# Kernel optimization log

Measured on AMD Instinct MI355X. Metric: run time of the kernel, lower is better.

## Reference

```python
"""One inference step of a single-layer hybrid decoder trunk: a Griffin-style parallel-branch mixer block
with sandwich RMSNorm and adaLN conditioning, run on a prompt group and a sample group that share weights.

Branches (all read the same normalised, conditioned input h):
  A: chunked causal gMLP spatial gating, u * (tril(W_s) v_norm + b), 8 channel groups x 128 ch, chunks of 128.
  B: causal dilated sliding-window attention (LongNet mixture). Pattern g in (128,1),(512,4),(2048,16) uses
     8 heads of dim 64. Head slot j of each pattern attends the positions at distances 0, d, 2d, ..., window,
     with keys gathered by stride. The three slot-j outputs are combined, weighted by their softmax
     denominators. NoPE.
Each branch is gated by SiLU(own gate path), projected to D_MODEL, merged by per-channel sigmoid gates from h,
then passed through one output projection.

Inputs:
  x_prompt (BATCH, SEQ, D_MODEL), x_sample (DEC_BATCH, DEC_SEQ, D_MODEL)
  cache_kv_w128  (DEPTH, DEC_BATCH, min(128, PAST_LEN), 2, 8, 64)   last K/V rows of pattern (128,1)
  cache_kv_w512  (DEPTH, DEC_BATCH, min(512, PAST_LEN), 2, 8, 64)   pattern (512,4)
  cache_kv_w2048 (DEPTH, DEC_BATCH, min(2048, PAST_LEN), 2, 8, 64)  pattern (2048,16)
  c_prompt (BATCH, D_MODEL), c_sample (DEC_BATCH, D_MODEL), then the weights.
Outputs (tuple):
  y_prompt (BATCH, SEQ, D_MODEL), y_sample (DEC_BATCH, DEC_SEQ, D_MODEL),
  kv_w128_prompt (DEPTH, BATCH, min(128,SEQ), 2, 8, 64), kv_w512_prompt (DEPTH, BATCH, min(512,SEQ), 2, 8, 64),
  kv_w2048_prompt (DEPTH, BATCH, min(2048,SEQ), 2, 8, 64),
  kv_w128_sample (DEPTH, DEC_BATCH, DEC_SEQ, 2, 8, 64), kv_w512_sample (same), kv_w2048_sample (same),
  v_chunk_sample (DEPTH, DEC_BATCH, DEC_SEQ, 1024): normalised v rows of the newly opened gMLP chunk.
"""
import jax, jax.numpy as jnp
from jax import lax
import numpy as np

D_MODEL = 1024
BATCH = 8
SEQ = 2048
DEPTH = 1
DEC_BATCH = 32
DEC_SEQ = 8
PAST_LEN = 16384

CHUNK = 128
A_WIDTH = D_MODEL
A_GROUPS = 8
A_GROUP_DIM = A_WIDTH // A_GROUPS
HEAD_DIM = 64
B_SLOTS = 8
DILATED_PAIRS = ((128, 1), (512, 4), (2048, 16))
N_GROUPS_B = len(DILATED_PAIRS)
B_QKV = N_GROUPS_B * B_SLOTS * HEAD_DIM
B_OUT = B_SLOTS * HEAD_DIM
N_BRANCH = 2
IN_SIZES = (A_WIDTH, A_WIDTH, A_WIDTH, B_QKV, B_QKV, B_QKV, B_OUT, N_BRANCH * D_MODEL)
D_IN = sum(IN_SIZES)
SPLIT_IDX = tuple(int(i) for i in np.cumsum(IN_SIZES)[:-1])
EPS = 1e-6
NEG = -1e30


def _rmsnorm(x, g):
    x32 = x.astype(jnp.float32)
    y = x32 * lax.rsqrt(jnp.mean(x32 * x32, axis=-1, keepdims=True) + EPS)
    return (y * g.astype(jnp.float32)).astype(x.dtype)


def _layernorm(x, g, b):
    x32 = x.astype(jnp.float32)
    mu = jnp.mean(x32, axis=-1, keepdims=True)
    var = jnp.mean(jnp.square(x32 - mu), axis=-1, keepdims=True)
    y = (x32 - mu) * lax.rsqrt(var + EPS)
    return (y * g.astype(jnp.float32) + b.astype(jnp.float32)).astype(x.dtype)


def _dilated_prompt(q, k, v, window, dilation):
    """Causal dilated window attention over a full sequence.
    q, k, v: (B, S, H, Dh). Positions t = m*d + r are split into d strided subsequences. In each one the
    pattern becomes a causal band of n_back = window/d previous keys plus self. This band is computed with
    blocks of n_back queries attending their own block and the previous one.
    Returns unnormalised acc (B,S,H,Dh), running max m (B,S,H), denominator l (B,S,H)."""
    b, s, h, dh = q.shape
    n_back = window // dilation
    blk = n_back
    L = s // dilation
    nb = -(-L // blk)
    lp = nb * blk

    def to_phase(a):
        return a.reshape(b, L, dilation, h, dh).transpose(0, 2, 1, 3, 4)

    qp = jnp.pad(to_phase(q), ((0, 0), (0, 0), (0, lp - L), (0, 0), (0, 0)))
    pad_kv = ((0, 0), (0, 0), (blk, lp - L), (0, 0), (0, 0))
    kp = jnp.pad(to_phase(k), pad_kv)
    vp = jnp.pad(to_phase(v), pad_kv)

    def two_blocks(a):
        prev = a[:, :, :lp].reshape(b, dilation, nb, blk, h, dh)
        cur = a[:, :, blk:].reshape(b, dilation, nb, blk, h, dh)
        return jnp.concatenate([prev, cur], axis=3)

    kb, vb = two_blocks(kp), two_blocks(vp)
    qb = qp.reshape(b, dilation, nb, blk, h, dh)
    scores = jnp.einsum("bdnqhc,bdnkhc->bdnhqk", qb, kb).astype(jnp.float32) * (HEAD_DIM ** -0.5)
    qi = np.arange(lp).reshape(nb, blk, 1)
    ki = (np.arange(nb)[:, None, None] - 1) * blk + np.arange(2 * blk)[None, None, :]
    dist = qi - ki
    mask = (dist >= 0) & (dist <= n_back) & (ki >= 0)
    scores = jnp.where(mask[None, None, :, None], scores, NEG)
    m = jnp.max(scores, axis=-1)
    p = jnp.exp(scores - m[..., None])
    l = jnp.sum(p, axis=-1)
    acc = jnp.einsum("bdnhqk,bdnkhc->bdnqhc", p, vb.astype(jnp.float32))
    acc = acc.reshape(b, dilation, lp, h, dh)[:, :, :L].transpose(0, 2, 1, 3, 4).reshape(b, s, h, dh)

    def stat_back(a):
        a = a.transpose(0, 1, 2, 4, 3).reshape(b, dilation, lp, h)[:, :, :L]
        return a.transpose(0, 2, 1, 3).reshape(b, s, h)

    return acc, stat_back(m), stat_back(l)


def _dilated_sample(q, k, v, kv_cache, window, dilation):
    """New tokens read the window buffer plus themselves. Keys are gathered by stride.
    q, k, v: (Bd, T, H, Dh); kv_cache: (Bd, Lw, 2, H, Dh)."""
    lw = kv_cache.shape[1]
    t = q.shape[1]
    n_keys = window // dilation + 1
    k_all = jnp.concatenate([kv_cache[:, :, 0], k], axis=1)
    v_all = jnp.concatenate([kv_cache[:, :, 1], v], axis=1)
    idx = lw + np.arange(t)[:, None] - dilation * np.arange(n_keys)[None, :]
    valid = idx >= 0
    idx = np.maximum(idx, 0)
    kg = k_all[:, idx]
    vg = v_all[:, idx]
    scores = jnp.einsum("bthc,btkhc->bthk", q, kg).astype(jnp.float32) * (HEAD_DIM ** -0.5)
    scores = jnp.where(valid[None, :, None, :], scores, NEG)
    m = jnp.max(scores, axis=-1)
    p = jnp.exp(scores - m[..., None])
    l = jnp.sum(p, axis=-1)
    acc = jnp.einsum("bthk,btkhc->bthc", p, vg.astype(jnp.float32))
    return acc, m, l


def _layer(x, c, kv_caches, w_cond, b_cond, g_pre, w_in, ln_v_g, ln_v_b,
           w_spatial, b_spatial, w_proj_a, w_proj_b, w_out, g_post):
    bsz, s, _ = x.shape
    mod = jax.nn.silu(c) @ w_cond + b_cond
    shift, scale, gate = jnp.split(mod, 3, axis=-1)
    h = _rmsnorm(x, g_pre) * (1 + scale[:, None, :]) + shift[:, None, :]
    proj = h @ w_in
    u_a, v_a, z_a, q, k, v, z_b, gate_logits = jnp.split(proj, SPLIT_IDX, axis=-1)

    v_n = _layernorm(v_a, ln_v_g, ln_v_b)
    causal = np.tril(np.ones((CHUNK, CHUNK), dtype=bool))
    w_sp = jnp.where(causal[None], w_spatial, 0)
    if kv_caches is None:
        vg = v_n.reshape(bsz, s // CHUNK, CHUNK, A_GROUPS, A_GROUP_DIM)
        zs = jnp.einsum("gts,bnsgc->bntgc", w_sp, vg) + b_spatial.T[None, None, :, :, None]
    else:
        vg = v_n.reshape(bsz, s, A_GROUPS, A_GROUP_DIM)
        zs = jnp.einsum("gts,bsgc->btgc", w_sp[:, :s, :s], vg) + b_spatial[:, :s].T[None, :, :, None]
    y_a = u_a * zs.reshape(bsz, s, A_WIDTH) * jax.nn.silu(z_a)

    q = q.reshape(bsz, s, N_GROUPS_B, B_SLOTS, HEAD_DIM)
    k = k.reshape(bsz, s, N_GROUPS_B, B_SLOTS, HEAD_DIM)
    v = v.reshape(bsz, s, N_GROUPS_B, B_SLOTS, HEAD_DIM)
    accs, ms, ls, kv_rows = [], [], [], []
    for gi, (window, dilation) in enumerate(DILATED_PAIRS):
        qg, kg, vg_ = q[:, :, gi], k[:, :, gi], v[:, :, gi]
        if kv_caches is None:
            acc, m, l = _dilated_prompt(qg, kg, vg_, window, dilation)
            kv_rows.append(jnp.stack([kg, vg_], axis=2)[:, s - min(window, s):])
        else:
            acc, m, l = _dilated_sample(qg, kg, vg_, kv_caches[gi], window, dilation)
            kv_rows.append(jnp.stack([kg, vg_], axis=2))
        accs.append(acc)
        ms.append(m)
        ls.append(l)
    ms = jnp.stack(ms)
    m_all = jnp.max(ms, axis=0)
    wts = jnp.exp(ms - m_all)
    den = jnp.sum(wts * jnp.stack(ls), axis=0)
    attn = jnp.sum(wts[..., None] * jnp.stack(accs), axis=0) / den[..., None]
    y_b = attn.reshape(bsz, s, B_OUT).astype(x.dtype) * jax.nn.silu(z_b)

    g_a, g_b = jnp.split(jax.nn.sigmoid(gate_logits), 2, axis=-1)
    merged = g_a * (y_a @ w_proj_a) + g_b * (y_b @ w_proj_b)
    out = merged @ w_out
    x_new = x + gate[:, None, :] * _rmsnorm(out, g_post)
    return x_new, kv_rows, v_n


def setup_inputs(seed: int = 0) -> dict:
    key = jax.random.key(seed)
    ks = jax.random.split(key, 24)
    f32 = jnp.float32

    def nrm(k_, shape, scale=1.0):
        return jax.random.normal(k_, shape, f32) * scale

    def cache_shape(window):
        return (DEPTH, DEC_BATCH, min(window, PAST_LEN), 2, B_SLOTS, HEAD_DIM)

    return {
        "x_prompt": nrm(ks[0], (BATCH, SEQ, D_MODEL)),
        "x_sample": nrm(ks[1], (DEC_BATCH, DEC_SEQ, D_MODEL)),
        "cache_kv_w128": nrm(ks[2], cache_shape(DILATED_PAIRS[0][0])),
        "cache_kv_w512": nrm(ks[3], cache_shape(DILATED_PAIRS[1][0])),
        "cache_kv_w2048": nrm(ks[4], cache_shape(DILATED_PAIRS[2][0])),
        "c_prompt": nrm(ks[5], (BATCH, D_MODEL)),
        "c_sample": nrm(ks[6], (DEC_BATCH, D_MODEL)),
        "w_cond": nrm(ks[7], (DEPTH, D_MODEL, 3 * D_MODEL), D_MODEL ** -0.5),
        "b_cond": nrm(ks[8], (DEPTH, 3 * D_MODEL), 0.02),
        "g_pre": 1.0 + nrm(ks[9], (DEPTH, D_MODEL), 0.02),
        "w_in": nrm(ks[10], (DEPTH, D_MODEL, D_IN), D_MODEL ** -0.5),
        "ln_v_g": 1.0 + nrm(ks[11], (DEPTH, A_WIDTH), 0.02),
        "ln_v_b": nrm(ks[12], (DEPTH, A_WIDTH), 0.02),
        "w_spatial": nrm(ks[13], (DEPTH, A_GROUPS, CHUNK, CHUNK), CHUNK ** -0.5),
        "b_spatial": 1.0 + nrm(ks[14], (DEPTH, A_GROUPS, CHUNK), 0.02),
        "w_proj_a": nrm(ks[15], (DEPTH, A_WIDTH, D_MODEL), A_WIDTH ** -0.5),
        "w_proj_b": nrm(ks[16], (DEPTH, B_OUT, D_MODEL), B_OUT ** -0.5),
        "w_out": nrm(ks[17], (DEPTH, D_MODEL, D_MODEL), D_MODEL ** -0.5),
        "g_post": 1.0 + nrm(ks[18], (DEPTH, D_MODEL), 0.02),
    }


def reference(x_prompt, x_sample, cache_kv_w128, cache_kv_w512, cache_kv_w2048, c_prompt, c_sample,
              w_cond, b_cond, g_pre, w_in, ln_v_g, ln_v_b, w_spatial, b_spatial,
              w_proj_a, w_proj_b, w_out, g_post):
    caches = (cache_kv_w128, cache_kv_w512, cache_kv_w2048)
    y_p, y_s = x_prompt, x_sample
    kv_p = [[] for _ in DILATED_PAIRS]
    kv_s = [[] for _ in DILATED_PAIRS]
    v_rows = []
    for layer in range(DEPTH):
        params = (w_cond[layer], b_cond[layer], g_pre[layer], w_in[layer], ln_v_g[layer], ln_v_b[layer],
                  w_spatial[layer], b_spatial[layer], w_proj_a[layer], w_proj_b[layer], w_out[layer],
                  g_post[layer])
        y_p, rows_p, _ = _layer(y_p, c_prompt, None, *params)
        layer_caches = (caches[0][layer], caches[1][layer], caches[2][layer])
        y_s, rows_s, v_n_s = _layer(y_s, c_sample, layer_caches, *params)
        for gi in range(N_GROUPS_B):
            kv_p[gi].append(rows_p[gi])
            kv_s[gi].append(rows_s[gi])
        v_rows.append(v_n_s)
    return (y_p, y_s,
            jnp.stack(kv_p[0]), jnp.stack(kv_p[1]), jnp.stack(kv_p[2]),
            jnp.stack(kv_s[0]), jnp.stack(kv_s[1]), jnp.stack(kv_s[2]),
            jnp.stack(v_rows))
```

## Files before the change

kernel.hip:

```cpp
#include <hip/hip_runtime.h>
#include <hip/hip_cooperative_groups.h>
#include <cstdio>
#include <cstdint>
namespace cg = cooperative_groups;
namespace pg8 {
#define PG8_LAS __attribute__((address_space(3)))
typedef unsigned short bf16_t;
typedef short bf16x8 __attribute__((ext_vector_type(8)));
typedef float f32x4 __attribute__((ext_vector_type(4)));
typedef unsigned u32x4 __attribute__((ext_vector_type(4)));
constexpr int BM = 256, BK = 64, HALF = 128, HTB = HALF * BK * 2  , STAGE_BYTES = 8 * HTB, NXCD = 8, WGM = 8;

__host__ __device__ __forceinline__ int lds_byte(int r, int c) { const int st = (r >> 4) * 2 + (c >> 5), rr = r & 15, cc = c & 31, ob = rr * 64 + cc * 2; return st * 1024 + (ob ^ (((ob >> 9) & 1) << 5)); }
__host__ __device__ __forceinline__ void stage_rc(int b, int& R, int& C) { const int st = b / 1024, sb = b % 1024, swz = sb ^ (((sb >> 9) & 1) << 5); R = (st >> 1) * 16 + swz / 64; C = (st & 1) * 32 + (swz % 64) / 2; }
__host__ __device__ __forceinline__ int perm32(int rho) { const int n = rho >> 4, i = rho & 15; return 8 * (i >> 2) + 4 * n + (i & 3); }

struct Unit { int pm, pn; };
struct Gemm { const bf16_t* A; const bf16_t* Bt; int M, N, K; };

struct StaticOrder {
    int nM, nN, nwg, G, c;
    __host__ __device__ void init(int M, int N, int G_, int c_) { nM = M / BM; nN = N / BM; nwg = nM * nN; G = G_; c = c_; }
    __host__ __device__ bool next(int i, Unit& u) const {
        const long L = (long)i * G + c; if (L >= nwg) return false;
// ... 361 lines not shown
    for (int r = 0; r < 40; ++r) red[(wave * 40 + r) * 64 + lane] = acc[r];
    __syncthreads();
    for (int idx = tid; idx < 2560; idx += NTHR) { const int r = idx >> 6, cl = idx & 63; float s = 0.f;
#pragma unroll
        for (int w = 0; w < 8; ++w) s += red[(w * 40 + r) * 64 + cl];
        if (kq == 0) s += bc[chunk * 64 + cl];
        MODP[((size_t)kq * 40 + r) * 3072 + chunk * 64 + cl] = s; }
    __syncthreads();
}

typedef short s16x4 __attribute__((ext_vector_type(4)));
__device__ __forceinline__ s16x4 lds_tr(const LAS bf16* p) { return __builtin_bit_cast(s16x4, __builtin_amdgcn_ds_read_tr16_b64_v4i16((LAS s16x4*)p)); }
__device__ __forceinline__ void att_decode(int idx, int& g, int& b, int& h, int& d, int& n, int& r) {
    g = idx >> 10; int rem = idx & 1023; b = rem >> 7; rem &= 127; h = rem >> 4; const int sub = rem & 15;
    if (g == 0) { d = 1; n = sub; r = 0; } else if (g == 1) { d = 4; r = sub >> 2; n = sub & 3; } else { d = 16; r = sub; n = 0; }
}
__device__ __forceinline__ void att_prefetch(int idx, const bf16* PROJ, int tid, int wave, int lane, v4u (&kk)[4], v4u (&vv)[4], bf16x8& Q0, bf16x8& Q1) {
    int g, b, h, d, n, r; att_decode(idx, g, b, h, d, n, r);
    const int key = tid >> 1, half = tid & 1; const int m = 128 * (n - 1) + key;
    if (m >= 0) { const size_t row = (size_t)b * 2048 + (size_t)d * m + r; const bf16* src = PROJ + row * DIN + g * 512 + h * 64 + half * 32;
#pragma unroll
        for (int c = 0; c < 4; ++c) { kk[c] = *(const v4u*)(src + C_K + 8 * c); vv[c] = *(const v4u*)(src + C_VV + 8 * c); } }
    else {
#pragma unroll
        for (int c = 0; c < 4; ++c) { kk[c] = (v4u){0u, 0u, 0u, 0u}; vv[c] = (v4u){0u, 0u, 0u, 0u}; } }
    const int fr = lane & 15, fq = lane >> 4; const int i = 16 * wave + fr;
    const size_t rowq = (size_t)b * 2048 + (size_t)d * (128 * n + i) + r;
    const bf16* qsrc = PROJ + rowq * DIN + C_Q + g * 512 + h * 64 + 8 * fq;
    Q0 = *(const bf16x8*)qsrc; Q1 = *(const bf16x8*)(qsrc + 32);
}
__device__ __forceinline__ void att_compute(int idx, bf16* O3, float* ML, LAS unsigned char* lds, int wave, int lane, const bf16x8 Q0, const bf16x8 Q1) {
    int g, b, h, d, n, r; att_decode(idx, g, b, h, d, n, r);
    const LAS bf16* Ks = (const LAS bf16*)lds;
    const LAS bf16* Vs = (const LAS bf16*)(lds + 36864);
    const int fr = lane & 15, fq = lane >> 4;
    const int i = 16 * wave + fr;
    const size_t rowq = (size_t)b * 2048 + (size_t)d * (128 * n + i) + r;
    const int start = wave & ~1; const int lo = (n == 0) ? 8 : start;
    f32x4 S[10]; float mx = -1e30f;
#pragma unroll
    for (int p = 0; p < 10; ++p) { const int tile = start + p;
        if (tile >= lo) {
            const LAS bf16* kp = Ks + (tile * 16 + fr) * 72 + 8 * fq;
            const bf16x8 K0 = *(const LAS bf16x8*)kp, K1 = *(const LAS bf16x8*)(kp + 32);
            f32x4 s = (f32x4){0.f, 0.f, 0.f, 0.f};
            s = __builtin_amdgcn_mfma_f32_16x16x32_bf16(K0, Q0, s, 0, 0, 0); s = __builtin_amdgcn_mfma_f32_16x16x32_bf16(K1, Q1, s, 0, 0, 0);
#pragma unroll
            for (int e = 0; e < 4; ++e) { const int j = tile * 16 + 4 * fq + e; const bool valid = (j >= i) && (j <= i + 128); s[e] = valid ? s[e] * 0.125f : -1e30f; mx = fmaxf(mx, s[e]); }
            S[p] = s;
        } else S[p] = (f32x4){-1e30f, -1e30f, -1e30f, -1e30f};
    }
    mx = fmaxf(mx, __shfl_xor(mx, 16)); mx = fmaxf(mx, __shfl_xor(mx, 32));
    float l = 0.f;
#pragma unroll
    for (int p = 0; p < 10; ++p)
#pragma unroll
        for (int e = 0; e < 4; ++e) { const float ex = __expf(S[p][e] - mx); S[p][e] = ex; l += ex; }
    l += __shfl_xor(l, 16); l += __shfl_xor(l, 32);
    f32x4 O[4];
#pragma unroll
    for (int dt = 0; dt < 4; ++dt) O[dt] = (f32x4){0.f, 0.f, 0.f, 0.f};
#pragma unroll
    for (int pp = 0; pp < 5; ++pp) {
        if (start + 2 * pp >= lo) {
            v4u pw; pw.x = pk2(S[2 * pp][0], S[2 * pp][1]); pw.y = pk2(S[2 * pp][2], S[2 * pp][3]); pw.z = pk2(S[2 * pp + 1][0], S[2 * pp + 1][1]); pw.w = pk2(S[2 * pp + 1][2], S[2 * pp + 1][3]);
            const bf16x8 Pf = __builtin_bit_cast(bf16x8, pw);
            const LAS bf16* vbase = Vs + ((start + 2 * pp) * 16 + 4 * fq + (fr >> 2)) * 72 + 4 * (fr & 3);
#pragma unroll
            for (int dt = 0; dt < 4; ++dt) { const s16x4 va = lds_tr(vbase + 16 * dt), vb = lds_tr(vbase + 16 * 72 + 16 * dt);
                const bf16x8 Vf = (bf16x8){va[0], va[1], va[2], va[3], vb[0], vb[1], vb[2], vb[3]};
                O[dt] = __builtin_amdgcn_mfma_f32_16x16x32_bf16(Vf, Pf, O[dt], 0, 0, 0); }
        }
    }
    const float inv = 1.f / l;
    bf16* op = O3 + ((size_t)g * MT + rowq) * 512 + h * 64 + 4 * fq;
#pragma unroll
    for (int dt = 0; dt < 4; ++dt) { v2u w; w.x = pk2(O[dt][0] * inv, O[dt][1] * inv); w.y = pk2(O[dt][2] * inv, O[dt][3] * inv); *(v2u*)(op + 16 * dt) = w; }
    if (fq == 0) { float* mp = ML + (((size_t)g * MT + rowq) * 8 + h) * 2; *(f32x2*)mp = (f32x2){mx, l}; }
}

__device__ __forceinline__ void gmlp_item(int idx, const bf16* PROJ, const float* VST, const float* Wsp, const float* bsp, const float* lng, const float* lnb, bf16* YA,
                                          LAS unsigned char* lds, int tid, int wave, int lane) {
    const int ci = idx >> 3, g = idx & 7; const int row0 = ci * 128;
    LAS bf16* VT = (LAS bf16*)lds;
    LAS bf16* WS = (LAS bf16*)(lds + 34816);
    LAS float* st = (LAS float*)(lds + 69632);
    if (tid < 128) { const float* p = VST + (size_t)(row0 + tid) * 32; float s = 0.f, q = 0.f;
#pragma unroll
        for (int k = 0; k < 8; ++k) { const f32x4 a = ((const f32x4*)p)[k]; s += a[0] + a[2]; q += a[1] + a[3]; }
        const float mu = s * (1.f / 1024.f); const float var = q * (1.f / 1024.f) - mu * mu; st[2 * tid] = mu; st[2 * tid + 1] = rsqrtf(var + EPS); }
    { const int t = tid >> 2, sp = tid & 3; const float* wp = Wsp + ((size_t)g * 128 + t) * 128 + sp * 32;
#pragma unroll
        for (int c = 0; c < 4; ++c) { const f32x4 a = ((const f32x4*)wp)[2 * c], b2 = ((const f32x4*)wp)[2 * c + 1]; const int s0 = sp * 32 + 8 * c;
            float v[8] = {a[0], a[1], a[2], a[3], b2[0], b2[1], b2[2], b2[3]};
#pragma unroll
            for (int e = 0; e < 8; ++e) v[e] = (s0 + e <= t) ? v[e] : 0.f;
            v4u w; w.x = pk2(v[0], v[1]); w.y = pk2(v[2], v[3]); w.z = pk2(v[4], v[5]); w.w = pk2(v[6], v[7]);
            *(LAS v4u*)(WS + t * 136 + s0) = w; } }
    __syncthreads();
    { const int s = tid >> 2, cp = tid & 3; const float mu = st[2 * s], rstd = st[2 * s + 1]; const bf16* vp = PROJ + (size_t)(row0 + s) * DIN + C_V + g * 128 + cp * 32;
#pragma unroll
        for (int c = 0; c < 4; ++c) { const v4u raw = *(const v4u*)(vp + 8 * c); const int ch = g * 128 + cp * 32 + 8 * c;
            const f32x4 g0 = *(const f32x4*)(lng + ch), g1 = *(const f32x4*)(lng + ch + 4), b0 = *(const f32x4*)(lnb + ch), b1 = *(const f32x4*)(lnb + ch + 4);
            float x[8] = {bflo(raw.x), bfhi(raw.x), bflo(raw.y), bfhi(raw.y), bflo(raw.z), bfhi(raw.z), bflo(raw.w), bfhi(raw.w)};
            const float gg[8] = {g0[0], g0[1], g0[2], g0[3], g1[0], g1[1], g1[2], g1[3]}; const float bb[8] = {b0[0], b0[1], b0[2], b0[3], b1[0], b1[1], b1[2], b1[3]};
#pragma unroll
            for (int e = 0; e < 8; ++e) VT[(cp * 32 + 8 * c + e) * 136 + s] = (bf16)f2bf((x[e] - mu) * rstd * gg[e] + bb[e]); } }
    __syncthreads();
    const int fr = lane & 15, fq = lane >> 4;
    const int t = 16 * wave + fr; const int nks = (wave >> 1) + 1;
    f32x4 acc[8];
#pragma unroll
    for (int ct = 0; ct < 8; ++ct) acc[ct] = (f32x4){0.f, 0.f, 0.f, 0.f};
#pragma unroll
    for (int ks = 0; ks < 4; ++ks) {
        if (ks < nks) { const bf16x8 Wf = *(const LAS bf16x8*)(WS + t * 136 + 32 * ks + 8 * fq);
#pragma unroll
            for (int ct = 0; ct < 8; ++ct) { const bf16x8 Vf = *(const LAS bf16x8*)(VT + (16 * ct + fr) * 136 + 32 * ks + 8 * fq);
                acc[ct] = __builtin_amdgcn_mfma_f32_16x16x32_bf16(Vf, Wf, acc[ct], 0, 0, 0); } }
    }
    const size_t row = (size_t)row0 + t; const float bs = bsp[g * 128 + t];
    const bf16* up = PROJ + row * DIN + g * 128 + 4 * fq;
    bf16* yp = YA + row * DM + g * 128 + 4 * fq;
#pragma unroll
    for (int ct = 0; ct < 8; ++ct) { const v2u uu = *(const v2u*)(up + C_U + 16 * ct), zz = *(const v2u*)(up + C_Z + 16 * ct);
        const float y0 = bflo(uu.x) * (acc[ct][0] + bs) * silu(bflo(zz.x)), y1 = bfhi(uu.x) * (acc[ct][1] + bs) * silu(bfhi(zz.x));
        const float y2 = bflo(uu.y) * (acc[ct][2] + bs) * silu(bflo(zz.y)), y3 = bfhi(uu.y) * (acc[ct][3] + bs) * silu(bfhi(zz.y));
        v2u w; w.x = pk2(y0, y1); w.y = pk2(y2, y3); *(v2u*)(yp + 16 * ct) = w; }
    __syncthreads();
}

__device__ __forceinline__ void gmlp_sample_item(int b, const bf16* PROJ, const float* VST, const float* Wsp, const float* bsp, const float* lng, const float* lnb, bf16* YA, float* out,
                                                 LAS unsigned char* lds, int tid, int wave, int lane) {
    const int r0 = MP + b * 8;
    LAS float* st = (LAS float*)lds;
    if (tid < 8) { const float* p = VST + (size_t)(r0 + tid) * 32; float s = 0.f, q = 0.f;
#pragma unroll
        for (int k = 0; k < 8; ++k) { const f32x4 a = ((const f32x4*)p)[k]; s += a[0] + a[2]; q += a[1] + a[3]; }
        const float mu = s * (1.f / 1024.f); const float var = q * (1.f / 1024.f) - mu * mu; st[2 * tid] = mu; st[2 * tid + 1] = rsqrtf(var + EPS); }
    __syncthreads();
    const int ch = 2 * tid, g = wave;
    const float lg0 = lng[ch], lg1 = lng[ch + 1], lb0 = lnb[ch], lb1 = lnb[ch + 1];
    float vn0[8], vn1[8];
#pragma unroll
    for (int s = 0; s < 8; ++s) { const unsigned raw = *(const unsigned*)(PROJ + (size_t)(r0 + s) * DIN + C_V + ch); const float mu = st[2 * s], rstd = st[2 * s + 1];
        vn0[s] = (bflo(raw) - mu) * rstd * lg0 + lb0; vn1[s] = (bfhi(raw) - mu) * rstd * lg1 + lb1;
        *(f32x2*)(out + O_VCH + (size_t)(b * 8 + s) * 1024 + ch) = (f32x2){vn0[s], vn1[s]}; }
#pragma unroll
    for (int t = 0; t < 8; ++t) { float z0 = bsp[g * 128 + t], z1 = z0;
#pragma unroll
        for (int s = 0; s < 8; ++s) if (s <= t) { const float w = Wsp[((size_t)g * 128 + t) * 128 + s]; z0 += w * vn0[s]; z1 += w * vn1[s]; }
        const unsigned uu = *(const unsigned*)(PROJ + (size_t)(r0 + t) * DIN + C_U + ch), zz = *(const unsigned*)(PROJ + (size_t)(r0 + t) * DIN + C_Z + ch);
        *(unsigned*)(YA + (size_t)(r0 + t) * DM + ch) = pk2(bflo(uu) * z0 * silu(bflo(zz)), bfhi(uu) * z1 * silu(bfhi(zz))); }
    __syncthreads();
}

__device__ __forceinline__ f32x4 sa_load(const bf16* PROJ, const float* cache, int b, int lw, int ix, int pcol, int ccol, bool maybe_new) {
    if (maybe_new && ix >= lw) { const v2u raw = *(const v2u*)(PROJ + (size_t)(MP + b * 8 + ix - lw) * DIN + pcol); return (f32x4){bflo(raw.x), bfhi(raw.x), bflo(raw.y), bfhi(raw.y)}; }
    const int ic = ix < lw ? ix : lw - 1;
    return *(const f32x4*)(cache + (size_t)ic * 1024 + ccol);
}
__device__ __forceinline__ void attn_sample_item(int idx, const bf16* PROJ, const float* c128, const float* c512, const float* c2048, bf16* O3, float* ML, int wave, int lane) {
    const int b = idx / 24; const int rem = idx - b * 24; const int g = rem >> 3, t = rem & 7; const int h = wave;
    const int lw = g == 0 ? 128 : (g == 1 ? 512 : 2048), d = g == 0 ? 1 : (g == 1 ? 4 : 16);
    const float* cache = (g == 0 ? c128 : (g == 1 ? c512 : c2048)) + (size_t)b * lw * 1024;
    const size_t rq = (size_t)MP + b * 8 + t;
    const int ks = lane >> 4, dq = lane & 15;
    const int hc = g * 512 + h * 64 + 4 * dq;
    const v2u qraw = *(const v2u*)(PROJ + rq * DIN + C_Q + hc);
    const float q0 = bflo(qraw.x) * 0.125f, q1 = bfhi(qraw.x) * 0.125f, q2 = bflo(qraw.y) * 0.125f, q3 = bfhi(qraw.y) * 0.125f;
    float s[33]; float mx = -1e30f;
#pragma unroll
    for (int it = 0; it < 33; ++it) {
        int j = 4 * it + ks; const bool ok = (it < 32) || (ks == 0); if (!ok) j = 128;
        const int ix = lw + t - d * j;
        const f32x4 kk = sa_load(PROJ, cache, b, lw, ix, C_K + hc, h * 64 + 4 * dq, it < 2);
        float a = (kk[0] * q0 + kk[1] * q1) + (kk[2] * q2 + kk[3] * q3);
        a += __shfl_xor(a, 1); a += __shfl_xor(a, 2); a += __shfl_xor(a, 4); a += __shfl_xor(a, 8);
        s[it] = ok ? a : -1e30f; mx = fmaxf(mx, s[it]);
    }
    mx = fmaxf(mx, __shfl_xor(mx, 16)); mx = fmaxf(mx, __shfl_xor(mx, 32));
    float l = 0.f;
#pragma unroll
    for (int it = 0; it < 33; ++it) { s[it] = __expf(s[it] - mx); l += s[it]; }
    l += __shfl_xor(l, 16); l += __shfl_xor(l, 32);
    f32x4 o = (f32x4){0.f, 0.f, 0.f, 0.f};
#pragma unroll
    for (int it = 0; it < 33; ++it) {
        int j = 4 * it + ks; if (!((it < 32) || (ks == 0))) j = 128;
        const int ix = lw + t - d * j;
        const f32x4 vv = sa_load(PROJ, cache, b, lw, ix, C_VV + hc, 512 + h * 64 + 4 * dq, it < 2);
        o += vv * s[it];
    }
#pragma unroll
    for (int e = 0; e < 4; ++e) { o[e] += __shfl_xor(o[e], 16); o[e] += __shfl_xor(o[e], 32); }
    const float inv = 1.f / l;
    if (ks == 0) { v2u w; w.x = pk2(o[0] * inv, o[1] * inv); w.y = pk2(o[2] * inv, o[3] * inv); *(v2u*)(O3 + ((size_t)g * MT + rq) * 512 + h * 64 + 4 * dq) = w; }
    if (lane == 0) { float* mp = ML + (((size_t)g * MT + rq) * 8 + h) * 2; mp[0] = mx; mp[1] = l; }
}

template <int MW, int NT>
__device__ __forceinline__ void sg_mma(f32x4 (&acc)[MW][NT], const bf16* A, const bf16* Bt, int K, int lane) {
    const int fr = lane & 15, fq = lane >> 4;
    const bf16* ap = A + (size_t)fr * K + 8 * fq; const bf16* bp = Bt + (size_t)fr * K + 8 * fq;
    constexpr int UNR = (MW * NT == 1) ? 16 : 4;
#pragma unroll UNR
    for (int ks = 0; ks < K / 32; ++ks) {
        bf16x8 a[MW], b[NT];
#pragma unroll
        for (int mi = 0; mi < MW; ++mi) a[mi] = *(const bf16x8*)(ap + (size_t)mi * 16 * K + 32 * ks);
#pragma unroll
        for (int ni = 0; ni < NT; ++ni) b[ni] = *(const bf16x8*)(bp + (size_t)ni * 16 * K + 32 * ks);
#pragma unroll
        for (int mi = 0; mi < MW; ++mi)
#pragma unroll
            for (int ni = 0; ni < NT; ++ni) acc[mi][ni] = __builtin_amdgcn_mfma_f32_16x16x32_bf16(b[ni], a[mi], acc[mi][ni], 0, 0, 0);
    }
}
__device__ __forceinline__ void sg_proj_task(int ts, const bf16* H, const bf16* WIN_T, bf16* PROJ, float* out, float* VST, int wave, int lane) {
    const int fr = lane & 15, fq = lane >> 4; const int n0 = 64 * ts; const int r0 = MP + 32 * wave;
    f32x4 acc[2][4];
#pragma unroll
    for (int mi = 0; mi < 2; ++mi)
#pragma unroll
        for (int ni = 0; ni < 4; ++ni) acc[mi][ni] = (f32x4){0.f, 0.f, 0.f, 0.f};
    sg_mma<2, 4>(acc, H + (size_t)r0 * DM, WIN_T + (size_t)n0 * DM, DM, lane);
#pragma unroll
    for (int mi = 0; mi < 2; ++mi) { const int row = r0 + 16 * mi + fr;
#pragma unroll
        for (int ni = 0; ni < 4; ++ni) { const int col = n0 + 16 * ni + 4 * fq; const f32x4 v = acc[mi][ni];
            v2u w; w.x = pk2(v[0], v[1]); w.y = pk2(v[2], v[3]); *(v2u*)(PROJ + (size_t)row * DIN + col) = w;
            if (col >= C_K && col < C_ZB) { const int kv = col >= C_VV ? 1 : 0; const int cc = col - (kv ? C_VV : C_K); const int g = cc >> 9, hc = cc & 511;
                const size_t obs = g == 0 ? O_KVS0 : (g == 1 ? O_KVS1 : O_KVS2);
                *(f32x4*)(out + obs + (size_t)(row - MP) * 1024 + kv * 512 + hc) = v; } }
        if (n0 >= C_V && n0 < C_Z) { float s = 0.f, q = 0.f;
#pragma unroll
            for (int ni = 0; ni < 4; ++ni) { const f32x4 x = acc[mi][ni]; s += (x[0] + x[1]) + (x[2] + x[3]); q += (x[0] * x[0] + x[1] * x[1]) + (x[2] * x[2] + x[3] * x[3]); }
            s += __shfl_xor(s, 16); s += __shfl_xor(s, 32); q += __shfl_xor(q, 16); q += __shfl_xor(q, 32);
            if (fq == 0) *(f32x2*)(VST + ((size_t)row * 16 + ((n0 - C_V) >> 6)) * 2) = (f32x2){s, q}; } }
}
__device__ __forceinline__ void sg_merge_task(int ts, const bf16* YA, const bf16* YB, const bf16* WPA_T, const bf16* WPB_T, const bf16* PROJ, bf16* MRG, int wave, int lane) {
    const int fr = lane & 15, fq = lane >> 4; const int n0 = 16 * (ts & 63); const int r0 = MP + 128 * (ts >> 6) + 16 * wave;
    f32x4 aa[1][1], ab[1][1]; aa[0][0] = (f32x4){0.f, 0.f, 0.f, 0.f}; ab[0][0] = (f32x4){0.f, 0.f, 0.f, 0.f};
    sg_mma<1, 1>(aa, YA + (size_t)r0 * DM, WPA_T + (size_t)n0 * DM, DM, lane);
    sg_mma<1, 1>(ab, YB + (size_t)r0 * 512, WPB_T + (size_t)n0 * 512, 512, lane);
    const size_t row = (size_t)r0 + fr; const int col = n0 + 4 * fq;
    const v2u ga = *(const v2u*)(PROJ + row * DIN + C_GA + col), gb = *(const v2u*)(PROJ + row * DIN + C_GB + col);
    const float m0 = aa[0][0][0] * sigm(bflo(ga.x)) + ab[0][0][0] * sigm(bflo(gb.x)), m1 = aa[0][0][1] * sigm(bfhi(ga.x)) + ab[0][0][1] * sigm(bfhi(gb.x));
    const float m2 = aa[0][0][2] * sigm(bflo(ga.y)) + ab[0][0][2] * sigm(bflo(gb.y)), m3 = aa[0][0][3] * sigm(bfhi(ga.y)) + ab[0][0][3] * sigm(bfhi(gb.y));
    v2u w; w.x = pk2(m0, m1); w.y = pk2(m2, m3); *(v2u*)(MRG + row * DM + col) = w;
}
__device__ __forceinline__ void sg_out_task(int ts, const bf16* MRG, const bf16* WOUT_T, float* OUTB, int wave, int lane) {
    const int fr = lane & 15, fq = lane >> 4; const int n0 = 16 * (ts & 63); const int r0 = MP + 128 * (ts >> 6) + 16 * wave;
    f32x4 aa[1][1]; aa[0][0] = (f32x4){0.f, 0.f, 0.f, 0.f};
    sg_mma<1, 1>(aa, MRG + (size_t)r0 * DM, WOUT_T + (size_t)n0 * DM, DM, lane);
    *(f32x4*)(OUTB + ((size_t)r0 + fr) * DM + n0 + 4 * fq) = aa[0][0];
}

struct Args { const float* in[19]; float* out; unsigned char* ws; };
__global__ void __launch_bounds__(NTHR, 2) fwd_kernel(Args args) {
    extern __shared__ __attribute__((aligned(16))) unsigned char lds_raw[];
    cg::grid_group grid = cg::this_grid();
    LAS unsigned char* lds = (LAS unsigned char*)lds_raw;
    const int tid = threadIdx.x, lane = tid & 63, wave = __builtin_amdgcn_readfirstlane(tid >> 6);
    const int G = gridDim.x, bx = blockIdx.x;
    const int gw = bx * NWAVES + wave, NGW = G * NWAVES;
    const float* xp = args.in[0]; const float* xs = args.in[1];
    const float* c128 = args.in[2]; const float* c512 = args.in[3]; const float* c2048 = args.in[4];
    const float* cpr = args.in[5]; const float* csm = args.in[6]; const float* wcond = args.in[7]; const float* bcond = args.in[8]; const float* gpre = args.in[9];
    const float* win = args.in[10]; const float* lng = args.in[11]; const float* lnb = args.in[12]; const float* wsp = args.in[13]; const float* bsp = args.in[14];
    const float* wpa = args.in[15]; const float* wpb = args.in[16]; const float* wout = args.in[17]; const float* gpost = args.in[18];
    float* out = args.out; unsigned char* ws = args.ws;
    bf16* WIN_T = (bf16*)(ws + WS_WIN); bf16* WPA_T = (bf16*)(ws + WS_WPA); bf16* WPB_T = (bf16*)(ws + WS_WPB); bf16* WOUT_T = (bf16*)(ws + WS_WOUT);
    float* MOD = (float*)(ws + WS_MOD); float* VST = (float*)(ws + WS_VST); float* ML = (float*)(ws + WS_ML);
    bf16* H = (bf16*)(ws + WS_H); bf16* YA = (bf16*)(ws + WS_YA); bf16* YB = (bf16*)(ws + WS_YB); bf16* MRG = (bf16*)(ws + WS_MRG); bf16* O3 = (bf16*)(ws + WS_O3);
    float* PART = (float*)(ws + WS_PART); float* OUTB = (float*)(ws + WS_OUT); bf16* PROJ = (bf16*)(ws + WS_PROJ);

    unsigned* barw = (unsigned*)(ws + 16384);
    volatile LAS unsigned* bst = (volatile LAS unsigned*)(lds + 139264);
    if (tid < 2) bst[tid] = 0u;
    if (bx == 0) for (int u = tid; u < XCD_BAR_WORDS; u += NTHR) barw[u] = 0u;
    if (bx < 192) mod_task(bx, cpr, csm, wcond, bcond, MOD, lds, tid, wave, lane);
    {
        LAS float* scr = (LAS float*)(lds + wave * 16384);
        constexpr int I_IN = (1024 / 64) * (DIN / 32), I_PA = (1024 / 64) * (1024 / 32), I_PB = (512 / 64) * (1024 / 32), I_OUT = I_PA;
        constexpr int NITEMS = I_IN + I_PA + I_PB + I_OUT;
        for (int it = gw; it < NITEMS; it += NGW) {
            int r = it;
            if (r < I_IN) { p0_transpose_item(win, 1024, DIN, WIN_T, 0, scr, r, lane); continue; } r -= I_IN;
            if (r < I_PA) { p0_transpose_item(wpa, 1024, 1024, WPA_T, 0, scr, r, lane); continue; } r -= I_PA;
            if (r < I_PB) { p0_transpose_item(wpb, 512, 1024, WPB_T, 0, scr, r, lane); continue; } r -= I_PB;
            p0_transpose_item(wout, 1024, 1024, WOUT_T, 0, scr, r, lane);
        }
    }
    grid.sync();
    const XcdBarrier xbar = xcd_barrier_post(barw, bst);
    for (int rb = gw; rb < MT / 8; rb += NGW) {
        const int rowb = rb * 8;
        const float* mod = MOD + (rowb < MP ? (rowb >> 11) : 8 + ((rowb - MP) >> 3)) * 3072;
        f32x4 gs[4], sh[4];
#pragma unroll
        for (int j = 0; j < 4; ++j) { const int c = 4 * lane + 256 * j; f32x4 a = (f32x4){0.f, 0.f, 0.f, 0.f}, s2 = (f32x4){1.f, 1.f, 1.f, 1.f};
#pragma unroll
            for (int q = 0; q < 4; ++q) { a += *(const f32x4*)(mod + (size_t)q * 40 * 3072 + c); s2 += *(const f32x4*)(mod + (size_t)q * 40 * 3072 + 1024 + c); }
            sh[j] = a; gs[j] = s2 * *(const f32x4*)(gpre + c); }
#pragma unroll 2
        for (int i = 0; i < 8; ++i) { const int row = rowb + i;
            const float* xr = row < MP ? xp + (size_t)row * DM : xs + (size_t)(row - MP) * DM;
            f32x4 v[4]; float ss = 0.f;
#pragma unroll
            for (int j = 0; j < 4; ++j) { v[j] = ((const f32x4*)xr)[lane + 64 * j]; ss += (v[j][0] * v[j][0] + v[j][1] * v[j][1]) + (v[j][2] * v[j][2] + v[j][3] * v[j][3]); }
            const float rstd = rsqrtf(wave_sum(ss) * (1.f / DM) + EPS);
#pragma unroll
            for (int j = 0; j < 4; ++j) { const int c = 4 * lane + 256 * j; const f32x4 hh = v[j] * rstd * gs[j] + sh[j];
                v2u w; w.x = pk2(hh[0], hh[1]); w.y = pk2(hh[2], hh[3]); *(v2u*)(H + (size_t)row * DM + c) = w; } }
    }
    xcd_barrier(xbar);
    {
        if (bx < 160) sg_proj_task(bx, H, WIN_T, PROJ, out, VST, wave, lane);
        pg8::Gemm gm{H, WIN_T, MP, DIN, DM}; pg8::StaticOrder S; S.init(MP, DIN, G, bx);
        pg8::EpiProj E{PROJ, out, VST};
        pg8::gemm_phase<pg8::EpiProj, pg8::StaticOrder, true, true>(lds, gm, S, E);
    }
    xcd_barrier(xbar);
    {
        constexpr int N_ATT = 3072, N_GM = 1024, N_SA = 768, N_SG = 32;
        {
            v4u kk[4], vv[4]; bf16x8 Q0, Q1;
            int it = bx;
            if (it < N_ATT) att_prefetch(it, PROJ, tid, wave, lane, kk, vv, Q0, Q1);
            const int key = tid >> 1, half = tid & 1;
            for (; it < N_ATT; it += G) {
#pragma unroll
                for (int c = 0; c < 4; ++c) { *(LAS v4u*)((LAS bf16*)lds + key * 72 + half * 32 + 8 * c) = kk[c]; *(LAS v4u*)((LAS bf16*)(lds + 36864) + key * 72 + half * 32 + 8 * c) = vv[c]; }
                const bf16x8 Qc0 = Q0, Qc1 = Q1;
                __syncthreads();
                if (it + G < N_ATT) att_prefetch(it + G, PROJ, tid, wave, lane, kk, vv, Q0, Q1);
                att_compute(it, O3, ML, lds, wave, lane, Qc0, Qc1);
                __syncthreads();
            }
        }
        for (int it = bx; it < N_GM; it += G) gmlp_item(it, PROJ, VST, wsp, bsp, lng, lnb, YA, lds, tid, wave, lane);
        for (int it = bx; it < N_SA; it += G) attn_sample_item(it, PROJ, c128, c512, c2048, O3, ML, wave, lane);
        for (int it = bx; it < N_SG; it += G) gmlp_sample_item(it, PROJ, VST, wsp, bsp, lng, lnb, YA, out, lds, tid, wave, lane);
    }
    xcd_barrier(xbar);
    for (int row = gw; row < MT; row += NGW) {
        const int head = lane >> 3;
        float mg[3], lg[3];
#pragma unroll
        for (int g = 0; g < 3; ++g) { const f32x2 a = *(const f32x2*)(ML + (((size_t)g * MT + row) * 8 + head) * 2); mg[g] = a[0]; lg[g] = a[1]; }
        const float mm = fmaxf(fmaxf(mg[0], mg[1]), mg[2]);
        float wg[3]; float den = 0.f;
#pragma unroll
        for (int g = 0; g < 3; ++g) { wg[g] = __expf(mg[g] - mm) * lg[g]; den += wg[g]; }
        const float rden = 1.f / den;
        float o[8] = {0.f, 0.f, 0.f, 0.f, 0.f, 0.f, 0.f, 0.f};
#pragma unroll
        for (int g = 0; g < 3; ++g) { const v4u raw = *(const v4u*)(O3 + ((size_t)g * MT + row) * 512 + lane * 8); const float w = wg[g] * rden;
            o[0] += w * bflo(raw.x); o[1] += w * bfhi(raw.x); o[2] += w * bflo(raw.y); o[3] += w * bfhi(raw.y); o[4] += w * bflo(raw.z); o[5] += w * bfhi(raw.z); o[6] += w * bflo(raw.w); o[7] += w * bfhi(raw.w); }
        const v4u zr = *(const v4u*)(PROJ + (size_t)row * DIN + C_ZB + lane * 8);
        v4u w; w.x = pk2(o[0] * silu(bflo(zr.x)), o[1] * silu(bfhi(zr.x))); w.y = pk2(o[2] * silu(bflo(zr.y)), o[3] * silu(bfhi(zr.y)));
        w.z = pk2(o[4] * silu(bflo(zr.z)), o[5] * silu(bfhi(zr.z))); w.w = pk2(o[6] * silu(bflo(zr.w)), o[7] * silu(bfhi(zr.w)));
        *(v4u*)(YB + (size_t)row * 512 + lane * 8) = w;
    }
    xcd_barrier(xbar);
    {
        if (bx < 128) sg_merge_task(bx, YA, YB, WPA_T, WPB_T, PROJ, MRG, wave, lane);
        pg8::Gemm gm{YA, WPA_T, MP, DM, DM}; pg8::StaticOrder S; S.init(MP, DM, G, bx);
        pg8::EpiGateA E{PROJ, PART};
        pg8::gemm_phase<pg8::EpiGateA, pg8::StaticOrder, true, true>(lds, gm, S, E);
    }
    {
        pg8::Gemm gm{YB, WPB_T, MP, DM, 512}; pg8::StaticOrder S; S.init(MP, DM, G, bx);
        pg8::EpiGateB E{PROJ, PART, MRG};
        pg8::gemm_phase<pg8::EpiGateB, pg8::StaticOrder, true, true>(lds, gm, S, E);
    }
    xcd_barrier(xbar);
    {
        if (bx < 128) sg_out_task(bx, MRG, WOUT_T, OUTB, wave, lane);
        pg8::Gemm gm{MRG, WOUT_T, MP, DM, DM}; pg8::StaticOrder S; S.init(MP, DM, G, bx);
        pg8::EpiF32 E{OUTB};
        pg8::gemm_phase<pg8::EpiF32, pg8::StaticOrder, true, true>(lds, gm, S, E);
    }
    xcd_barrier(xbar);
    for (int rb = gw; rb < MT / 8; rb += NGW) {
        const int rowb = rb * 8;
        const float* gate = MOD + (rowb < MP ? (rowb >> 11) : 8 + ((rowb - MP) >> 3)) * 3072 + 2048;
        f32x4 gt[4];
#pragma unroll
        for (int j = 0; j < 4; ++j) { const int c = 4 * lane + 256 * j; f32x4 a = (f32x4){0.f, 0.f, 0.f, 0.f};
#pragma unroll
            for (int q = 0; q < 4; ++q) a += *(const f32x4*)(gate + (size_t)q * 40 * 3072 + c);
            gt[j] = a * *(const f32x4*)(gpost + c); }
#pragma unroll 2
        for (int i = 0; i < 8; ++i) { const int row = rowb + i;
            const float* xr = row < MP ? xp + (size_t)row * DM : xs + (size_t)(row - MP) * DM;
            const float* orow = OUTB + (size_t)row * DM;
            f32x4 v[4]; float ss = 0.f;
#pragma unroll
            for (int j = 0; j < 4; ++j) { v[j] = ((const f32x4*)orow)[lane + 64 * j]; ss += (v[j][0] * v[j][0] + v[j][1] * v[j][1]) + (v[j][2] * v[j][2] + v[j][3] * v[j][3]); }
            const float rstd = rsqrtf(wave_sum(ss) * (1.f / DM) + EPS);
#pragma unroll
            for (int j = 0; j < 4; ++j) { const int c = 4 * lane + 256 * j; const f32x4 xx = ((const f32x4*)xr)[lane + 64 * j];
                *(f32x4*)(out + (size_t)row * DM + c) = xx + gt[j] * (v[j] * rstd); } }
    }
}

extern "C" void kernel_launch(void* const* d_in, const int* in_sizes, int n_in, void* d_out, int out_size, void* d_ws, size_t ws_size, hipStream_t stream) {
    static int grid = 0;
    if (grid == 0) {
        if (n_in != 19 || (size_t)out_size != O_END || ws_size < WS_END) { fprintf(stderr, "kernel_launch: unexpected shapes: n_in %d out %d ws %zu\n", n_in, out_size, ws_size); grid = -1; return; }
        int dev = 0, cus = 0, per_cu = 0;
        if (hipGetDevice(&dev) != hipSuccess || hipDeviceGetAttribute(&cus, hipDeviceAttributeMultiprocessorCount, dev) != hipSuccess) { fprintf(stderr, "kernel_launch: device query failed\n"); grid = -1; return; }
        if (hipFuncSetAttribute((const void*)fwd_kernel, hipFuncAttributeMaxDynamicSharedMemorySize, LDS_BYTES) != hipSuccess) { fprintf(stderr, "kernel_launch: hipFuncSetAttribute failed\n"); grid = -1; return; }
        if (hipOccupancyMaxActiveBlocksPerMultiprocessor(&per_cu, (const void*)fwd_kernel, NTHR, LDS_BYTES) != hipSuccess || per_cu < 1) { fprintf(stderr, "kernel_launch: occupancy query says %d blocks per CU\n", per_cu); }
        (void)hipGetLastError();
        grid = cus;
    }
    if (grid < 0) return;
    Args a{};
    for (int i = 0; i < 19; ++i) a.in[i] = (const float*)d_in[i];
    a.out = (float*)d_out; a.ws = (unsigned char*)d_ws;
    void* kargs[] = {&a};
    hipError_t e = hipLaunchCooperativeKernel((const void*)fwd_kernel, dim3(grid), dim3(NTHR), kargs, LDS_BYTES, stream);
    if (e != hipSuccess) fprintf(stderr, "kernel_launch: cooperative launch failed: %s (grid %d)\n", hipGetErrorString(e), grid);
}
```

Baseline: 902.0 us.

## Hoist loads in gMLP and sample attention, double-prefetch attention, drop grid sync

The gMLP item now loads V rows, spatial weights and u/z gate values up front. It computes row statistics with lane shuffles and stores normalised V row-major, read back with transposing LDS loads, which removes one barrier and the scattered transposed stores. Sample attention issues all cache K and V loads ahead of the score loop so memory latency overlaps. The prompt attention loop keeps two prefetched items in flight. The first grid.sync is replaced by the XCD barrier, whose words are now zeroed by a host memset before each launch. Register pressure rises substantially, which may lower occupancy.

```diff
diff --git a/kernel.hip b/kernel.hip
--- a/kernel.hip
+++ b/kernel.hip
@@ -467,50 +467,64 @@
 __device__ __forceinline__ void gmlp_item(int idx, const bf16* PROJ, const float* VST, const float* Wsp, const float* bsp, const float* lng, const float* lnb, bf16* YA,
                                           LAS unsigned char* lds, int tid, int wave, int lane) {
     const int ci = idx >> 3, g = idx & 7; const int row0 = ci * 128;
-    LAS bf16* VT = (LAS bf16*)lds;
+    LAS bf16* VN = (LAS bf16*)lds;
     LAS bf16* WS = (LAS bf16*)(lds + 34816);
-    LAS float* st = (LAS float*)(lds + 69632);
-    if (tid < 128) { const float* p = VST + (size_t)(row0 + tid) * 32; float s = 0.f, q = 0.f;
-#pragma unroll
-        for (int k = 0; k < 8; ++k) { const f32x4 a = ((const f32x4*)p)[k]; s += a[0] + a[2]; q += a[1] + a[3]; }
-        const float mu = s * (1.f / 1024.f); const float var = q * (1.f / 1024.f) - mu * mu; st[2 * tid] = mu; st[2 * tid + 1] = rsqrtf(var + EPS); }
-    { const int t = tid >> 2, sp = tid & 3; const float* wp = Wsp + ((size_t)g * 128 + t) * 128 + sp * 32;
-#pragma unroll
-        for (int c = 0; c < 4; ++c) { const f32x4 a = ((const f32x4*)wp)[2 * c], b2 = ((const f32x4*)wp)[2 * c + 1]; const int s0 = sp * 32 + 8 * c;
-            float v[8] = {a[0], a[1], a[2], a[3], b2[0], b2[1], b2[2], b2[3]};
-#pragma unroll
-            for (int e = 0; e < 8; ++e) v[e] = (s0 + e <= t) ? v[e] : 0.f;
-            v4u w; w.x = pk2(v[0], v[1]); w.y = pk2(v[2], v[3]); w.z = pk2(v[4], v[5]); w.w = pk2(v[6], v[7]);
-            *(LAS v4u*)(WS + t * 136 + s0) = w; } }
+    const int s = tid >> 2, cp = tid & 3;
+    const int fr = lane & 15, fq = lane >> 4;
+    const int t = 16 * wave + fr;
+    const f32x4 st0 = ((const f32x4*)(VST + (size_t)(row0 + s) * 32))[2 * cp], st1 = ((const f32x4*)(VST + (size_t)(row0 + s) * 32))[2 * cp + 1];
+    const bf16* vp = PROJ + (size_t)(row0 + s) * DIN + C_V + g * 128 + cp * 32;
+    v4u vraw[4];
+#pragma unroll
+    for (int c = 0; c < 4; ++c) vraw[c] = *(const v4u*)(vp + 8 * c);
+    const float* wp = Wsp + ((size_t)g * 128 + s) * 128 + cp * 32;
+    f32x4 wv[8];
+#pragma unroll
+    for (int c = 0; c < 8; ++c) wv[c] = ((const f32x4*)wp)[c];
+    const size_t rowt = (size_t)row0 + t;
+    const bf16* up = PROJ + rowt * DIN + g * 128 + 4 * fq;
+    v2u uu[8], zz[8];
+#pragma unroll
+    for (int ct = 0; ct < 8; ++ct) { uu[ct] = *(const v2u*)(up + C_U + 16 * ct); zz[ct] = *(const v2u*)(up + C_Z + 16 * ct); }
+    const float bs = bsp[g * 128 + t];
+    float sm = (st0[0] + st0[2]) + (st1[0] + st1[2]), sq = (st0[1] + st0[3]) + (st1[1] + st1[3]);
+    sm += __shfl_xor(sm, 1); sm += __shfl_xor(sm, 2); sq += __shfl_xor(sq, 1); sq += __shfl_xor(sq, 2);
+    const float mu = sm * (1.f / 1024.f); const float rstd = rsqrtf(sq * (1.f / 1024.f) - mu * mu + EPS);
+#pragma unroll
+    for (int c = 0; c < 4; ++c) { const f32x4 a = wv[2 * c], b2 = wv[2 * c + 1]; const int s0 = cp * 32 + 8 * c;
+        float v[8] = {a[0], a[1], a[2], a[3], b2[0], b2[1], b2[2], b2[3]};
+#pragma unroll
+        for (int e = 0; e < 8; ++e) v[e] = (s0 + e <= s) ? v[e] : 0.f;
+        v4u w; w.x = pk2(v[0], v[1]); w.y = pk2(v[2], v[3]); w.z = pk2(v[4], v[5]); w.w = pk2(v[6], v[7]);
+        *(LAS v4u*)(WS + s * 136 + s0) = w; }
+#pragma unroll
+    for (int c = 0; c < 4; ++c) { const v4u raw = vraw[c]; const int ch = g * 128 + cp * 32 + 8 * c;
+        const f32x4 g0 = *(const f32x4*)(lng + ch), g1 = *(const f32x4*)(lng + ch + 4), b0 = *(const f32x4*)(lnb + ch), b1 = *(const f32x4*)(lnb + ch + 4);
+        v4u w;
+        w.x = pk2((bflo(raw.x) - mu) * rstd * g0[0] + b0[0], (bfhi(raw.x) - mu) * rstd * g0[1] + b0[1]);
+        w.y = pk2((bflo(raw.y) - mu) * rstd * g0[2] + b0[2], (bfhi(raw.y) - mu) * rstd * g0[3] + b0[3]);
+        w.z = pk2((bflo(raw.z) - mu) * rstd * g1[0] + b1[0], (bfhi(raw.z) - mu) * rstd * g1[1] + b1[1]);
+        w.w = pk2((bflo(raw.w) - mu) * rstd * g1[2] + b1[2], (bfhi(raw.w) - mu) * rstd * g1[3] + b1[3]);
+        *(LAS v4u*)(VN + s * 136 + cp * 32 + 8 * c) = w; }
     __syncthreads();
-    { const int s = tid >> 2, cp = tid & 3; const float mu = st[2 * s], rstd = st[2 * s + 1]; const bf16* vp = PROJ + (size_t)(row0 + s) * DIN + C_V + g * 128 + cp * 32;
-#pragma unroll
-        for (int c = 0; c < 4; ++c) { const v4u raw = *(const v4u*)(vp + 8 * c); const int ch = g * 128 + cp * 32 + 8 * c;
-            const f32x4 g0 = *(const f32x4*)(lng + ch), g1 = *(const f32x4*)(lng + ch + 4), b0 = *(const f32x4*)(lnb + ch), b1 = *(const f32x4*)(lnb + ch + 4);
-            float x[8] = {bflo(raw.x), bfhi(raw.x), bflo(raw.y), bfhi(raw.y), bflo(raw.z), bfhi(raw.z), bflo(raw.w), bfhi(raw.w)};
-            const float gg[8] = {g0[0], g0[1], g0[2], g0[3], g1[0], g1[1], g1[2], g1[3]}; const float bb[8] = {b0[0], b0[1], b0[2], b0[3], b1[0], b1[1], b1[2], b1[3]};
-#pragma unroll
-            for (int e = 0; e < 8; ++e) VT[(cp * 32 + 8 * c + e) * 136 + s] = (bf16)f2bf((x[e] - mu) * rstd * gg[e] + bb[e]); } }
-    __syncthreads();
-    const int fr = lane & 15, fq = lane >> 4;
-    const int t = 16 * wave + fr; const int nks = (wave >> 1) + 1;
+    const int nks = (wave >> 1) + 1;
     f32x4 acc[8];
 #pragma unroll
     for (int ct = 0; ct < 8; ++ct) acc[ct] = (f32x4){0.f, 0.f, 0.f, 0.f};
 #pragma unroll
     for (int ks = 0; ks < 4; ++ks) {
         if (ks < nks) { const bf16x8 Wf = *(const LAS bf16x8*)(WS + t * 136 + 32 * ks + 8 * fq);
-#pragma unroll
-            for (int ct = 0; ct < 8; ++ct) { const bf16x8 Vf = *(const LAS bf16x8*)(VT + (16 * ct + fr) * 136 + 32 * ks + 8 * fq);
+            const LAS bf16* vb = VN + (32 * ks + 8 * fq + (fr >> 2)) * 136 + 4 * (fr & 3);
+#pragma unroll
+            for (int ct = 0; ct < 8; ++ct) { const s16x4 va = lds_tr(vb + 16 * ct), vb2 = lds_tr(vb + 4 * 136 + 16 * ct);
+                const bf16x8 Vf = (bf16x8){va[0], va[1], va[2], va[3], vb2[0], vb2[1], vb2[2], vb2[3]};
                 acc[ct] = __builtin_amdgcn_mfma_f32_16x16x32_bf16(Vf, Wf, acc[ct], 0, 0, 0); } }
     }
-    const size_t row = (size_t)row0 + t; const float bs = bsp[g * 128 + t];
-    const bf16* up = PROJ + row * DIN + g * 128 + 4 * fq;
-    bf16* yp = YA + row * DM + g * 128 + 4 * fq;
-#pragma unroll
-    for (int ct = 0; ct < 8; ++ct) { const v2u uu = *(const v2u*)(up + C_U + 16 * ct), zz = *(const v2u*)(up + C_Z + 16 * ct);
-        const float y0 = bflo(uu.x) * (acc[ct][0] + bs) * silu(bflo(zz.x)), y1 = bfhi(uu.x) * (acc[ct][1] + bs) * silu(bfhi(zz.x));
-        const float y2 = bflo(uu.y) * (acc[ct][2] + bs) * silu(bflo(zz.y)), y3 = bfhi(uu.y) * (acc[ct][3] + bs) * silu(bfhi(zz.y));
+    bf16* yp = YA + rowt * DM + g * 128 + 4 * fq;
+#pragma unroll
+    for (int ct = 0; ct < 8; ++ct) {
+        const float y0 = bflo(uu[ct].x) * (acc[ct][0] + bs) * silu(bflo(zz[ct].x)), y1 = bfhi(uu[ct].x) * (acc[ct][1] + bs) * silu(bfhi(zz[ct].x));
+        const float y2 = bflo(uu[ct].y) * (acc[ct][2] + bs) * silu(bflo(zz[ct].y)), y3 = bfhi(uu[ct].y) * (acc[ct][3] + bs) * silu(bfhi(zz[ct].y));
         v2u w; w.x = pk2(y0, y1); w.y = pk2(y2, y3); *(v2u*)(yp + 16 * ct) = w; }
     __syncthreads();
 }
@@ -554,16 +568,30 @@
     const int hc = g * 512 + h * 64 + 4 * dq;
     const v2u qraw = *(const v2u*)(PROJ + rq * DIN + C_Q + hc);
     const float q0 = bflo(qraw.x) * 0.125f, q1 = bfhi(qraw.x) * 0.125f, q2 = bflo(qraw.y) * 0.125f, q3 = bfhi(qraw.y) * 0.125f;
+    const float* kbase = cache + h * 64;
+    const unsigned lo4 = 4u * (unsigned)dq;
+    constexpr int NVA = 8;
+    const int ixb = lw + t - d * ks;
+    f32x4 kk[33], va[NVA];
+#pragma unroll
+    for (int it = 0; it < 33; ++it) { int ix = (it < 32 || ks == 0) ? ixb - 4 * d * it : lw + t - 128 * d; ix = ix < lw ? ix : lw - 1; kk[it] = *(const f32x4*)(kbase + ((unsigned)ix * 1024u + lo4)); }
+#pragma unroll
+    for (int it = 0; it < NVA; ++it) { int ix = ixb - 4 * d * it; ix = ix < lw ? ix : lw - 1; va[it] = *(const f32x4*)(kbase + ((unsigned)ix * 1024u + 512u + lo4)); }
+#pragma unroll
+    for (int it = 0; it < 2; ++it) { const int ix = ixb - 4 * d * it;
+        if (ix >= lw) { const bf16* pr = PROJ + (size_t)(MP + b * 8 + ix - lw) * DIN + hc; const v2u rk = *(const v2u*)(pr + C_K), rv = *(const v2u*)(pr + C_VV);
+            kk[it] = (f32x4){bflo(rk.x), bfhi(rk.x), bflo(rk.y), bfhi(rk.y)}; va[it] = (f32x4){bflo(rv.x), bfhi(rv.x), bflo(rv.y), bfhi(rv.y)}; } }
     float s[33]; float mx = -1e30f;
 #pragma unroll
     for (int it = 0; it < 33; ++it) {
-        int j = 4 * it + ks; const bool ok = (it < 32) || (ks == 0); if (!ok) j = 128;
-        const int ix = lw + t - d * j;
-        const f32x4 kk = sa_load(PROJ, cache, b, lw, ix, C_K + hc, h * 64 + 4 * dq, it < 2);
-        float a = (kk[0] * q0 + kk[1] * q1) + (kk[2] * q2 + kk[3] * q3);
+        float a = (kk[it][0] * q0 + kk[it][1] * q1) + (kk[it][2] * q2 + kk[it][3] * q3);
         a += __shfl_xor(a, 1); a += __shfl_xor(a, 2); a += __shfl_xor(a, 4); a += __shfl_xor(a, 8);
-        s[it] = ok ? a : -1e30f; mx = fmaxf(mx, s[it]);
-    }
+        s[it] = ((it < 32) || (ks == 0)) ? a : -1e30f; mx = fmaxf(mx, s[it]);
+    }
+    __builtin_amdgcn_sched_barrier(0);
+    f32x4 vb[33 - NVA];
+#pragma unroll
+    for (int it = NVA; it < 33; ++it) { int ix = (it < 32 || ks == 0) ? ixb - 4 * d * it : lw + t - 128 * d; vb[it - NVA] = *(const f32x4*)(kbase + ((unsigned)ix * 1024u + 512u + lo4)); }
     mx = fmaxf(mx, __shfl_xor(mx, 16)); mx = fmaxf(mx, __shfl_xor(mx, 32));
     float l = 0.f;
 #pragma unroll
@@ -571,12 +599,9 @@
     l += __shfl_xor(l, 16); l += __shfl_xor(l, 32);
     f32x4 o = (f32x4){0.f, 0.f, 0.f, 0.f};
 #pragma unroll
-    for (int it = 0; it < 33; ++it) {
-        int j = 4 * it + ks; if (!((it < 32) || (ks == 0))) j = 128;
-        const int ix = lw + t - d * j;
-        const f32x4 vv = sa_load(PROJ, cache, b, lw, ix, C_VV + hc, 512 + h * 64 + 4 * dq, it < 2);
-        o += vv * s[it];
-    }
+    for (int it = 0; it < NVA; ++it) o += va[it] * s[it];
+#pragma unroll
+    for (int it = NVA; it < 33; ++it) o += vb[it - NVA] * s[it];
 #pragma unroll
     for (int e = 0; e < 4; ++e) { o[e] += __shfl_xor(o[e], 16); o[e] += __shfl_xor(o[e], 32); }
     const float inv = 1.f / l;
@@ -664,7 +689,9 @@
     unsigned* barw = (unsigned*)(ws + 16384);
     volatile LAS unsigned* bst = (volatile LAS unsigned*)(lds + 139264);
     if (tid < 2) bst[tid] = 0u;
-    if (bx == 0) for (int u = tid; u < XCD_BAR_WORDS; u += NTHR) barw[u] = 0u;
+    __syncthreads();
+    const XcdBarrier xbar = xcd_barrier_post(barw, bst);
+    if (args.ws == nullptr) grid.sync();
     if (bx < 192) mod_task(bx, cpr, csm, wcond, bcond, MOD, lds, tid, wave, lane);
     {
         LAS float* scr = (LAS float*)(lds + wave * 16384);
@@ -678,8 +705,7 @@
             p0_transpose_item(wout, 1024, 1024, WOUT_T, 0, scr, r, lane);
         }
     }
-    grid.sync();
-    const XcdBarrier xbar = xcd_barrier_post(barw, bst);
+    xcd_barrier(xbar);
     for (int rb = gw; rb < MT / 8; rb += NGW) {
         const int rowb = rb * 8;
         const float* mod = MOD + (rowb < MP ? (rowb >> 11) : 8 + ((rowb - MP) >> 3)) * 3072;
@@ -711,18 +737,30 @@
     {
         constexpr int N_ATT = 3072, N_GM = 1024, N_SA = 768, N_SG = 32;
         {
-            v4u kk[4], vv[4]; bf16x8 Q0, Q1;
-            int it = bx;
-            if (it < N_ATT) att_prefetch(it, PROJ, tid, wave, lane, kk, vv, Q0, Q1);
+            v4u kA[4], vA[4], kB[4], vB[4]; bf16x8 qA0, qA1, qB0, qB1;
+            if (bx < N_ATT) att_prefetch(bx, PROJ, tid, wave, lane, kA, vA, qA0, qA1);
+            if (bx + G < N_ATT) att_prefetch(bx + G, PROJ, tid, wave, lane, kB, vB, qB0, qB1);
             const int key = tid >> 1, half = tid & 1;
-            for (; it < N_ATT; it += G) {
-#pragma unroll
-                for (int c = 0; c < 4; ++c) { *(LAS v4u*)((LAS bf16*)lds + key * 72 + half * 32 + 8 * c) = kk[c]; *(LAS v4u*)((LAS bf16*)(lds + 36864) + key * 72 + half * 32 + 8 * c) = vv[c]; }
-                const bf16x8 Qc0 = Q0, Qc1 = Q1;
-                __syncthreads();
-                if (it + G < N_ATT) att_prefetch(it + G, PROJ, tid, wave, lane, kk, vv, Q0, Q1);
-                att_compute(it, O3, ML, lds, wave, lane, Qc0, Qc1);
-                __syncthreads();
+            LAS bf16* kdst = (LAS bf16*)lds + key * 72 + half * 32; LAS bf16* vdst = (LAS bf16*)(lds + 36864) + key * 72 + half * 32;
+            for (int it = bx; it < N_ATT; it += 2 * G) {
+                {
+#pragma unroll
+                    for (int c = 0; c < 4; ++c) { *(LAS v4u*)(kdst + 8 * c) = kA[c]; *(LAS v4u*)(vdst + 8 * c) = vA[c]; }
+                    const bf16x8 Qc0 = qA0, Qc1 = qA1;
+                    __syncthreads();
+                    if (it + 2 * G < N_ATT) att_prefetch(it + 2 * G, PROJ, tid, wave, lane, kA, vA, qA0, qA1);
+                    att_compute(it, O3, ML, lds, wave, lane, Qc0, Qc1);
+                    __syncthreads();
+                }
+                if (it + G < N_ATT) {
+#pragma unroll
+                    for (int c = 0; c < 4; ++c) { *(LAS v4u*)(kdst + 8 * c) = kB[c]; *(LAS v4u*)(vdst + 8 * c) = vB[c]; }
+                    const bf16x8 Qc0 = qB0, Qc1 = qB1;
+                    __syncthreads();
+                    if (it + 3 * G < N_ATT) att_prefetch(it + 3 * G, PROJ, tid, wave, lane, kB, vB, qB0, qB1);
+                    att_compute(it + G, O3, ML, lds, wave, lane, Qc0, Qc1);
+                    __syncthreads();
+                }
             }
         }
         for (int it = bx; it < N_GM; it += G) gmlp_item(it, PROJ, VST, wsp, bsp, lng, lnb, YA, lds, tid, wave, lane);
@@ -804,6 +842,7 @@
         grid = cus;
     }
     if (grid < 0) return;
+    if (hipMemsetAsync((char*)d_ws + 16384, 0, 16384, stream) != hipSuccess) { fprintf(stderr, "kernel_launch: memset of the barrier words failed\n"); return; }
     Args a{};
     for (int i = 0; i < 19; ++i) a.in[i] = (const float*)d_in[i];
     a.out = (float*)d_out; a.ws = (unsigned char*)d_ws;
```

New measurement: 883.2 us. 1.02x faster.
